# Kernel tuning notes

Measured on AMD Instinct MI355X. Metric: run time of the kernel, lower is better.

## Reference

```python
"""One inference step (prompt group + sample group) of a 2-layer hybrid decoder.

Each layer: x += W_o( sig(gA(h)) * Up_A(RWKV7(h)) + sig(gB(h)) * Up_B(Pool(h)) ), h = RMSNorm(x);
            x += W2 relu(W1 RMSNorm(x))^2 ; final RMSNorm.
All branch inputs and both gates come from ONE combined input projection of h.
Mixer A: RWKV-7 time mixing (8 heads x 64) with per-token recurrence.
Mixer B: multi-scale causal mean pooling (4 groups x 128, windows 2/4/8/16) minus the token.

Inputs:
  x_prompt    (BATCH, SEQ, D_MODEL)        positions 0..SEQ-1, empty past
  x_sample    (DEC_BATCH, DEC_SEQ, D_MODEL) positions PAST_LEN..PAST_LEN+DEC_SEQ-1
  state_shift (DEPTH, DEC_BATCH, D_SHIFT)   previous token's RWKV projection columns
  state_pool  (DEPTH, DEC_BATCH, POOL_BUF, D_POOL) last 15 pooling-branch input rows
  state_wkv   (DEPTH, DEC_BATCH, N_HEADS_A, HEAD_DIM, HEAD_DIM) RWKV-7 state [value, key]
  followed by the weights.
Output tuple:
  (y_prompt (BATCH, SEQ, D_MODEL), y_sample (DEC_BATCH, DEC_SEQ, D_MODEL),
   prompt_shift (DEPTH, BATCH, D_SHIFT), prompt_pool (DEPTH, BATCH, POOL_BUF, D_POOL),
   prompt_wkv (DEPTH, BATCH, N_HEADS_A, HEAD_DIM, HEAD_DIM),
   sample_shift (DEPTH, DEC_BATCH, D_SHIFT), sample_pool (DEPTH, DEC_BATCH, POOL_BUF, D_POOL),
   sample_wkv (DEPTH, DEC_BATCH, N_HEADS_A, HEAD_DIM, HEAD_DIM))
"""
import jax, jax.numpy as jnp
from jax import lax

D_MODEL = 1024
BATCH = 8
SEQ = 2048
DEPTH = 2
DEC_BATCH = 128
DEC_SEQ = 8
PAST_LEN = 16384

HEAD_DIM = 64
D_A = D_MODEL // 2
N_HEADS_A = D_A // HEAD_DIM
LORA_W = 64
LORA_A = 64
LORA_G = 128
D_SHIFT = 3 * D_A + LORA_W + LORA_A + LORA_G
D_POOL = D_MODEL - D_A
POOL_WINDOWS = (2, 4, 8, 16)
N_POOL_GROUPS = len(POOL_WINDOWS)
POOL_GD = D_POOL // N_POOL_GROUPS
POOL_BUF = max(POOL_WINDOWS) - 1
D_IN = D_SHIFT + D_POOL + 2 * D_MODEL
D_FF = 4 * D_MODEL
RMS_EPS = 1e-6
GN_EPS = HEAD_DIM * 1e-5
L2_EPS = 1e-12


def _rmsnorm(x, g):
    xf = x.astype(jnp.float32)
    y = xf * lax.rsqrt(jnp.mean(xf * xf, axis=-1, keepdims=True) + RMS_EPS)
    return (y * g.astype(jnp.float32)).astype(x.dtype)


def _wkv7_scan(r, w, k, v, a, b, s0):
    def step(s, inp):
        rt, wt, kt, vt, at, bt = inp
        sa = jnp.einsum('bhij,bhj->bhi', s, at)
        s = s * wt[:, :, None, :] + sa[..., None] * bt[:, :, None, :] + vt[..., None] * kt[:, :, None, :]
        y = jnp.einsum('bhij,bhj->bhi', s, rt)
        return s, y
    xs = (jnp.moveaxis(r, 1, 0), jnp.moveaxis(w, 1, 0), jnp.moveaxis(k, 1, 0),
          jnp.moveaxis(v, 1, 0), jnp.moveaxis(a, 1, 0), jnp.moveaxis(b, 1, 0))
    s_final, ys = lax.scan(step, s0, xs)
    return jnp.moveaxis(ys, 0, 1), s_final


def _mixer(h, shift_prev, pool_prev, wkv_prev, pos0,
           w_in, mu_shift, decay0, w_decay2, a0, w_a2, w_g2, k_k, k_a, r_k,
           ln_x_g, ln_x_b, w_a_up, w_pool, pool_scale, w_b_up, w_o):
    f32 = jnp.float32
    bsz, t_len, _ = h.shape
    z = h @ w_in
    z_rw = z[..., :D_SHIFT]
    u = z[..., D_SHIFT:D_SHIFT + D_POOL]
    gate_a = jax.nn.sigmoid(z[..., D_SHIFT + D_POOL:D_SHIFT + D_POOL + D_MODEL].astype(f32))
    gate_b = jax.nn.sigmoid(z[..., D_SHIFT + D_POOL + D_MODEL:].astype(f32))

    z_prev = jnp.concatenate([shift_prev[:, None, :].astype(z.dtype), z_rw[:, :-1]], axis=1)
    zs = (z_rw + (z_prev - z_rw) * mu_shift).astype(f32)
    o1, o2, o3 = D_A, 2 * D_A, 3 * D_A
    o4 = o3 + LORA_W
    o5 = o4 + LORA_A
    r = zs[..., :o1]
    k = zs[..., o1:o2]
    v = zs[..., o2:o3]
    lw = zs[..., o3:o4]
    la = zs[..., o4:o5]
    lg = zs[..., o5:]
    w_log = -jax.nn.softplus(-(decay0.astype(f32) + jnp.tanh(lw) @ w_decay2.astype(f32))) - 0.5
    decay = jnp.exp(-jnp.exp(w_log))
    a_in = jax.nn.sigmoid(a0.astype(f32) + la @ w_a2.astype(f32))
    g = jax.nn.sigmoid(lg) @ w_g2.astype(f32)
    hs = (bsz, t_len, N_HEADS_A, HEAD_DIM)
    kk = (k * k_k.astype(f32)).reshape(hs)
    kk = kk / jnp.maximum(jnp.sqrt(jnp.sum(kk * kk, axis=-1, keepdims=True)), L2_EPS)
    k = k * (1.0 + (a_in - 1.0) * k_a.astype(f32))
    rh = r.reshape(hs)
    kh = k.reshape(hs)
    vh = v.reshape(hs)
    ah = a_in.reshape(hs)
    y, wkv_new = _wkv7_scan(rh, decay.reshape(hs), kh, vh, -kk, kk * ah, wkv_prev.astype(f32))
    mu = jnp.mean(y, axis=-1, keepdims=True)
    var = jnp.mean(jnp.square(y - mu), axis=-1, keepdims=True)
    yn = ((y - mu) * lax.rsqrt(var + GN_EPS)).reshape(bsz, t_len, D_A)
    yn = yn * ln_x_g.astype(f32) + ln_x_b.astype(f32)
    bonus = (jnp.sum(rh * kh * r_k.astype(f32), axis=-1, keepdims=True) * vh).reshape(bsz, t_len, D_A)
    a_out = (((yn + bonus) * g).astype(h.dtype)) @ w_a_up

    full = jnp.concatenate([pool_prev.astype(u.dtype), u], axis=1)
    csum = lax.cumsum(full.astype(f32), axis=1)
    csum = jnp.concatenate([jnp.zeros_like(csum[:, :1]), csum], axis=1)
    pos = pos0 + jnp.arange(t_len)
    means = []
    for gi, win in enumerate(POOL_WINDOWS):
        sl = slice(gi * POOL_GD, (gi + 1) * POOL_GD)
        win_sum = (csum[:, POOL_BUF + 1:POOL_BUF + 1 + t_len, sl]
                   - csum[:, POOL_BUF + 1 - win:POOL_BUF + 1 - win + t_len, sl])
        cnt = jnp.minimum(pos + 1, win).astype(f32)[None, :, None]
        means.append(win_sum / cnt)
    p = (jnp.concatenate(means, axis=-1) - u.astype(f32)).astype(h.dtype)
    p = p.reshape(bsz, t_len, N_POOL_GROUPS, POOL_GD)
    p = jnp.einsum('btgc,gcd->btgd', p, w_pool).reshape(bsz, t_len, D_POOL) * pool_scale
    b_out = p @ w_b_up

    merged = (gate_a * a_out + gate_b * b_out).astype(h.dtype)
    out = merged @ w_o
    return out, z_rw[:, -1], full[:, -POOL_BUF:], wkv_new.astype(wkv_prev.dtype)


def _trunk(x, shift0, pool0, wkv0, pos0, norm1_g, norm2_g, final_norm_g, mixer_w, w_ff1, w_ff2):
    shifts, pools, wkvs = [], [], []
    for l in range(DEPTH):
        h = _rmsnorm(x, norm1_g[l])
        m, s_sh, s_pl, s_wk = _mixer(h, shift0[l], pool0[l], wkv0[l], pos0,
                                     *[wt[l] for wt in mixer_w])
        x = x + m
        h = _rmsnorm(x, norm2_g[l])
        x = x + jnp.square(jax.nn.relu(h @ w_ff1[l])) @ w_ff2[l]
        shifts.append(s_sh)
        pools.append(s_pl)
        wkvs.append(s_wk)
    return _rmsnorm(x, final_norm_g), jnp.stack(shifts), jnp.stack(pools), jnp.stack(wkvs)


def setup_inputs(seed: int = 0) -> dict:
    key = jax.random.key(seed)
    ks = jax.random.split(key, 32)

    def nrm(k, shape, scale):
        return jax.random.normal(k, shape, jnp.float32) * scale

    L = DEPTH
    return {
        'x_prompt': nrm(ks[0], (BATCH, SEQ, D_MODEL), 1.0),
        'x_sample': nrm(ks[1], (DEC_BATCH, DEC_SEQ, D_MODEL), 1.0),
        'state_shift': nrm(ks[2], (L, DEC_BATCH, D_SHIFT), 1.0),
        'state_pool': nrm(ks[3], (L, DEC_BATCH, POOL_BUF, D_POOL), 1.0),
        'state_wkv': nrm(ks[4], (L, DEC_BATCH, N_HEADS_A, HEAD_DIM, HEAD_DIM), 0.3),
        'norm1_g': 1.0 + nrm(ks[5], (L, D_MODEL), 0.05),
        'w_in': nrm(ks[6], (L, D_MODEL, D_IN), D_MODEL ** -0.5),
        'mu_shift': jax.random.uniform(ks[7], (L, D_SHIFT), jnp.float32, 0.1, 0.9),
        'decay0': -1.0 + nrm(ks[8], (L, D_A), 0.5),
        'w_decay2': nrm(ks[9], (L, LORA_W, D_A), 0.1 * LORA_W ** -0.5),
        'a0': nrm(ks[10], (L, D_A), 0.1),
        'w_a2': nrm(ks[11], (L, LORA_A, D_A), 0.5 * LORA_A ** -0.5),
        'w_g2': nrm(ks[12], (L, LORA_G, D_A), LORA_G ** -0.5),
        'k_k': 0.85 + nrm(ks[13], (L, D_A), 0.05),
        'k_a': 1.0 + nrm(ks[14], (L, D_A), 0.05),
        'r_k': nrm(ks[15], (L, N_HEADS_A, HEAD_DIM), 0.1),
        'ln_x_g': 1.0 + nrm(ks[16], (L, D_A), 0.05),
        'ln_x_b': nrm(ks[17], (L, D_A), 0.02),
        'w_a_up': nrm(ks[18], (L, D_A, D_MODEL), D_A ** -0.5),
        'w_pool': nrm(ks[19], (L, N_POOL_GROUPS, POOL_GD, POOL_GD), POOL_GD ** -0.5),
        'pool_scale': 1.0 + nrm(ks[20], (L, D_POOL), 0.1),
        'w_b_up': nrm(ks[21], (L, D_POOL, D_MODEL), D_POOL ** -0.5),
        'w_o': nrm(ks[22], (L, D_MODEL, D_MODEL), D_MODEL ** -0.5),
        'norm2_g': 1.0 + nrm(ks[23], (L, D_MODEL), 0.05),
        'w_ff1': nrm(ks[24], (L, D_MODEL, D_FF), D_MODEL ** -0.5),
        'w_ff2': nrm(ks[25], (L, D_FF, D_MODEL), D_FF ** -0.5),
        'final_norm_g': 1.0 + nrm(ks[26], (D_MODEL,), 0.05),
    }


def reference(x_prompt, x_sample, state_shift, state_pool, state_wkv,
              norm1_g, w_in, mu_shift, decay0, w_decay2, a0, w_a2, w_g2, k_k, k_a, r_k,
              ln_x_g, ln_x_b, w_a_up, w_pool, pool_scale, w_b_up, w_o,
              norm2_g, w_ff1, w_ff2, final_norm_g):
    mixer_w = (w_in, mu_shift, decay0, w_decay2, a0, w_a2, w_g2, k_k, k_a, r_k,
               ln_x_g, ln_x_b, w_a_up, w_pool, pool_scale, w_b_up, w_o)
    bsz = x_prompt.shape[0]
    shift_zero = jnp.zeros((DEPTH, bsz, D_SHIFT), state_shift.dtype)
    pool_zero = jnp.zeros((DEPTH, bsz, POOL_BUF, D_POOL), state_pool.dtype)
    wkv_zero = jnp.zeros((DEPTH, bsz, N_HEADS_A, HEAD_DIM, HEAD_DIM), state_wkv.dtype)
    y_prompt, p_shift, p_pool, p_wkv = _trunk(
        x_prompt, shift_zero, pool_zero, wkv_zero, 0,
        norm1_g, norm2_g, final_norm_g, mixer_w, w_ff1, w_ff2)
    y_sample, s_shift, s_pool, s_wkv = _trunk(
        x_sample, state_shift, state_pool, state_wkv, PAST_LEN,
        norm1_g, norm2_g, final_norm_g, mixer_w, w_ff1, w_ff2)
    return (y_prompt, y_sample, p_shift, p_pool, p_wkv, s_shift, s_pool, s_wkv)
```

## Files before the change

### kernel.hip

```cpp
#include <hip/hip_runtime.h>
#include <hip/hip_cooperative_groups.h>
#include <cstdio>
#include <cstddef>
namespace cg = cooperative_groups;

#ifndef MULTI_LAUNCH
#define MULTI_LAUNCH 0
#endif

#define LAS __attribute__((address_space(3)))
typedef unsigned short bf16_t;
typedef short bf16x8 __attribute__((ext_vector_type(8)));
typedef float f32x4 __attribute__((ext_vector_type(4)));
typedef float f32x2 __attribute__((ext_vector_type(2)));
typedef unsigned u32x4 __attribute__((ext_vector_type(4)));
typedef unsigned u32x2 __attribute__((ext_vector_type(2)));

constexpr int T_ALL = 17408, T_P = 16384, SEQ = 2048, DSEQ = 8, NB = 8, NSB = 128;
constexpr int DM = 1024, DIN = 4352, DSH = 1792, DA = 512, DFF = 4096;
constexpr int O_LORA = 1536, O_U = 1792, O_GA = 2304, O_GB = 3328;
constexpr int LDS_BYTES = 131072 + 16;

constexpr size_t OUT_Y = 0;
constexpr size_t OUT_PSHIFT = 17825792;
// ... 266 lines not shown
            }
    }
};
template <int MODE> struct EpiGate {
    static constexpr bool PERM = true;
    bf16_t* z;
    __device__ __forceinline__ void operator()(const f32x4 (&acc)[2][2][4][2], const Unit& u, int wr, int wc, int fr, int fq) const {
        const int row0 = u.pm * 256 + wr * 64 + fr, col0 = u.pn * 256 + wc * 32 + 8 * fq;
#pragma unroll
        for (int ai = 0; ai < 2; ++ai)
#pragma unroll
            for (int m = 0; m < 4; ++m) {
                bf16_t* rowp = z + (size_t)(row0 + ai * 128 + m * 16) * DIN + col0;
#pragma unroll
                for (int bj = 0; bj < 2; ++bj) {
                    const u32x4 gw = *(const u32x4*)(rowp + (MODE == 0 ? O_GB : O_GA) + bj * 128);
                    f32x4 g0, g1; unpack8(gw, g0, g1);
                    f32x4 v0, v1;
#pragma unroll
                    for (int j = 0; j < 4; ++j) { v0[j] = sigmoidf_(g0[j]) * acc[ai][bj][m][0][j]; v1[j] = sigmoidf_(g1[j]) * acc[ai][bj][m][1][j]; }
                    if (MODE == 1) { const u32x4 mw = *(const u32x4*)(rowp + bj * 128); f32x4 m0, m1; unpack8(mw, m0, m1); v0 += m0; v1 += m1; }
                    *(u32x4*)(rowp + bj * 128) = pack8(v0, v1); }
            }
    }
};
struct EpiMergePub {
    static constexpr bool PERM = true;
    bf16_t* z; unsigned* ready; int row_off, pm_off;
    __device__ __forceinline__ void operator()(const f32x4 (&acc)[2][2][4][2], const Unit& u, int wr, int wc, int fr, int fq) const {
        const __amdgpu_buffer_rsrc_t rsrc = __builtin_amdgcn_make_buffer_rsrc((void*)z, 0, T_ALL * DIN * 2, 0x00020000);
        const int row0 = row_off + u.pm * 256 + wr * 64 + fr, col0 = u.pn * 256 + wc * 32 + 8 * fq;
#pragma unroll
        for (int ai = 0; ai < 2; ++ai)
#pragma unroll
            for (int m = 0; m < 4; ++m) {
                const int row = row0 + ai * 128 + m * 16;
                const bf16_t* rowp = z + (size_t)row * DIN + col0;
#pragma unroll
                for (int bj = 0; bj < 2; ++bj) {
                    const u32x4 gw = *(const u32x4*)(rowp + O_GA + bj * 128);
                    f32x4 g0, g1; unpack8(gw, g0, g1);
                    f32x4 v0, v1;
#pragma unroll
                    for (int j = 0; j < 4; ++j) { v0[j] = sigmoidf_(g0[j]) * acc[ai][bj][m][0][j]; v1[j] = sigmoidf_(g1[j]) * acc[ai][bj][m][1][j]; }
                    const u32x4 mw = *(const u32x4*)(rowp + bj * 128); f32x4 m0, m1; unpack8(mw, m0, m1); v0 += m0; v1 += m1;
                    __builtin_amdgcn_raw_buffer_store_b128(pack8(v0, v1), rsrc, (unsigned)(((size_t)row * DIN + col0 + bj * 128) * 2), 0, 16  ); }
            }
        asm volatile("s_waitcnt vmcnt(0)" ::: "memory");
        if (fr == 0 && fq == 0) (void)__hip_atomic_fetch_add(ready + 64 * (pm_off + u.pm), 1u, __ATOMIC_RELAXED, __HIP_MEMORY_SCOPE_AGENT);
    }
};
struct EpiRes {
    static constexpr bool PERM = false;
    const float* xoldA; const float* xoldB;
    float* xf; bf16_t* xb; float* ssq;
    __device__ __forceinline__ void operator()(const f32x4 (&acc)[2][2][4][2], const Unit& u, int wr, int wc, int fr, int fq) const {
        const int row0 = u.pm * 256 + wr * 64 + fr, col0 = u.pn * 256 + wc * 32 + 4 * fq;
        const float* xo = (u.pm < 64) ? xoldA : (xoldB - (size_t)T_P * DM);
#pragma unroll
        for (int ai = 0; ai < 2; ++ai)
#pragma unroll
            for (int m = 0; m < 4; ++m) {
                const int row = row0 + ai * 128 + m * 16; const size_t ro = (size_t)row * DM + col0;
                float s = 0.f;
#pragma unroll
                for (int bj = 0; bj < 2; ++bj)
#pragma unroll
                    for (int n = 0; n < 2; ++n) {
                        const size_t o = ro + bj * 128 + n * 16;
                        const f32x4 xn = *(const f32x4*)(xo + o) + acc[ai][bj][m][n];
                        *(f32x4*)(xf + o) = xn;
                        u32x2 w; w.x = pk2(xn[0], xn[1]); w.y = pk2(xn[2], xn[3]); *(u32x2*)(xb + o) = w;
                        s += (xn[0] * xn[0] + xn[1] * xn[1]) + (xn[2] * xn[2] + xn[3] * xn[3]);
                    }
                s += __shfl_xor(s, 16); s += __shfl_xor(s, 32);
                if (fq == 0) ssq[(size_t)row * 16 + u.pn * 4 + wc] = s;
            }
    }
};

#define RAW_BARRIER() do { asm volatile("s_waitcnt lgkmcnt(0)" ::: "memory"); __builtin_amdgcn_s_barrier(); asm volatile("" ::: "memory"); } while (0)
__device__ void transpose_convert(const float* src, int K, int N, const float* gain, bf16_t* dst, float* tile  , int wg0 = 0, int wgn = 0) {
    int tid_ = threadIdx.x; asm volatile("" : "+v"(tid_));
    const int tid = tid_, ntn = N / 64, ntiles = (K / 64) * ntn, nwg = wgn > 0 ? wgn : (int)gridDim.x - wg0;
    if ((int)blockIdx.x < wg0 || (int)blockIdx.x >= wg0 + nwg) return;
    const int r = tid >> 4, c4 = (tid & 15) * 4, n = tid >> 3, k8 = (tid & 7) * 8;
    int t = (int)blockIdx.x - wg0;
    f32x4 v0, v1; float g0 = 1.f, g1 = 1.f;
    if (t < ntiles) { const int k0 = (t / ntn) * 64, n0 = (t % ntn) * 64;
        v0 = *(const f32x4*)(src + (size_t)(k0 + r) * N + n0 + c4); v1 = *(const f32x4*)(src + (size_t)(k0 + r + 32) * N + n0 + c4);
        if (gain) { g0 = gain[k0 + r]; g1 = gain[k0 + r + 32]; } }
    for (; t < ntiles; t += nwg) {
        const int k0 = (t / ntn) * 64, n0 = (t % ntn) * 64;
        tile[r * 65 + c4 + 0] = v0[0] * g0; tile[r * 65 + c4 + 1] = v0[1] * g0; tile[r * 65 + c4 + 2] = v0[2] * g0; tile[r * 65 + c4 + 3] = v0[3] * g0;
        tile[(r + 32) * 65 + c4 + 0] = v1[0] * g1; tile[(r + 32) * 65 + c4 + 1] = v1[1] * g1; tile[(r + 32) * 65 + c4 + 2] = v1[2] * g1; tile[(r + 32) * 65 + c4 + 3] = v1[3] * g1;
        const int tn = t + nwg;
        if (tn < ntiles) { const int k1 = (tn / ntn) * 64, n1 = (tn % ntn) * 64;
            v0 = *(const f32x4*)(src + (size_t)(k1 + r) * N + n1 + c4); v1 = *(const f32x4*)(src + (size_t)(k1 + r + 32) * N + n1 + c4);
            if (gain) { g0 = gain[k1 + r]; g1 = gain[k1 + r + 32]; } }
        RAW_BARRIER();
        { u32x4 w;
          w.x = pk2(tile[(k8 + 0) * 65 + n], tile[(k8 + 1) * 65 + n]); w.y = pk2(tile[(k8 + 2) * 65 + n], tile[(k8 + 3) * 65 + n]);
          w.z = pk2(tile[(k8 + 4) * 65 + n], tile[(k8 + 5) * 65 + n]); w.w = pk2(tile[(k8 + 6) * 65 + n], tile[(k8 + 7) * 65 + n]);
          *(u32x4*)(dst + (size_t)(n0 + n) * K + k0 + k8) = w; }
        RAW_BARRIER();
    }
}
__device__ void convert_lora_pool(int l, int wg0 = 0, int wgn = 0) {
    const int nwg_ = wgn > 0 ? wgn : (int)gridDim.x - wg0;
    if ((int)blockIdx.x < wg0 || (int)blockIdx.x >= wg0 + nwg_) return;
    const int gtid = ((int)blockIdx.x - wg0) * 512 + threadIdx.x, nth = nwg_ * 512;
    { const float* wd = KP(w_decay2) + (size_t)l * 64 * 512; const float* wa = KP(w_a2) + (size_t)l * 64 * 512; const float* wg = KP(w_g2) + (size_t)l * 128 * 512;
      bf16_t* LoraT = KP(LoraT);
      for (int i = gtid; i < 1536 * 256; i += nth) { const int n = i >> 8, k = i & 255; float v = 0.f;
        if (n < 512) { if (k < 64) v = wd[k * 512 + n]; }
        else if (n < 1024) { if (k >= 64 && k < 128) v = wa[(k - 64) * 512 + (n - 512)]; }
        else { if (k >= 128) v = wg[(k - 128) * 512 + (n - 1024)]; }
        LoraT[i] = f2bf(v); } }
    { const float* wp = KP(w_pool) + (size_t)l * 4 * 128 * 128; bf16_t* PoolT = KP(PoolT);
      for (int i = gtid; i < 512 * 512; i += nth) { const int n = i >> 9, k = i & 511; const int g = n >> 7, d = n & 127; float v = 0.f;
        if ((k >> 7) == g) v = wp[(g * 128 + (k & 127)) * 128 + d];
        PoolT[i] = f2bf(v); } }
}
__device__ void convert_rest(int l, float* tile) {
    transpose_convert(KP(w_b_up) + (size_t)l * 512 * DM, 512, DM, nullptr, KP(BupT), tile);
    transpose_convert(KP(w_a_up) + (size_t)l * 512 * DM, 512, DM, nullptr, KP(AupT), tile);
    transpose_convert(KP(w_o) + (size_t)l * DM * DM, DM, DM, nullptr, KP(WoT), tile);
    transpose_convert(KP(w_ff1) + (size_t)l * DM * DFF, DM, DFF, KP(norm2_g) + (size_t)l * DM, KP(Wff1T), tile);
    transpose_convert(KP(w_ff2) + (size_t)l * DFF * DM, DFF, DM, nullptr, KP(Wff2T), tile);
}

__device__ void phase_prologue(float* tile) {
    transpose_convert(KP(w_in), DM, DIN, KP(norm1_g), KP(WinT), tile);
    convert_lora_pool(0);
    const float* x_prompt = KP(x_prompt); const float* x_sample = KP(x_sample); bf16_t* xb = KP(xb); float* ssq = KP(ssq);
    const int lane = threadIdx.x & 63, gw = blockIdx.x * 8 + (threadIdx.x >> 6), nw = gridDim.x * 8;
    for (int row = gw; row < T_ALL; row += nw) {
        const float* xr = row < T_P ? x_prompt + (size_t)row * DM : x_sample + (size_t)(row - T_P) * DM;
        float s = 0.f;
#pragma unroll
        for (int i = 0; i < 4; ++i) { const int c = i * 256 + lane * 4; const f32x4 v = *(const f32x4*)(xr + c);
            s += (v[0] * v[0] + v[1] * v[1]) + (v[2] * v[2] + v[3] * v[3]);
            u32x2 w; w.x = pk2(v[0], v[1]); w.y = pk2(v[2], v[3]); *(u32x2*)(xb + (size_t)row * DM + c) = w; }
#pragma unroll
        for (int o = 32; o >= 1; o >>= 1) s += __shfl_xor(s, o);
        if (lane < 16) ssq[(size_t)row * 16 + lane] = lane == 0 ? s : 0.f;
    }
}

struct Tok { int is_s, seq, t; };
__device__ __forceinline__ Tok tok_decode(int tok) { Tok r; if (tok < T_P) { r.is_s = 0; r.seq = tok >> 11; r.t = tok & 2047; } else { r.is_s = 1; r.seq = (tok - T_P) >> 3; r.t = (tok - T_P) & 7; } return r; }

__device__ void phase_e1(int l) {
    const int gtid = blockIdx.x * 512 + threadIdx.x, nth = gridDim.x * 512;
    const bf16_t* z = KP(z); bf16_t* pbuf = KP(xb);
    bf16_t* Lb = KP(L);
    const float* mu = KP(mu_shift) + (size_t)l * DSH;
    const float* st_shift = KP(state_shift) + (size_t)l * NSB * DSH;
    const float* st_pool = KP(state_pool) + (size_t)l * NSB * 15 * 512;
    float* out = KP(out);
    for (int it = gtid; it < T_ALL * 32; it += nth) {
        const int tok = it >> 5, v = it & 31; const Tok tk = tok_decode(tok);
        const int c = O_LORA + v * 8; const bf16_t* zr = z + (size_t)tok * DIN + c;
        f32x4 x0, x1, p0, p1; unpack8(*(const u32x4*)zr, x0, x1);
        if (tk.t > 0) unpack8(*(const u32x4*)(zr - DIN), p0, p1);
        else if (tk.is_s) { const float* sp = st_shift + (size_t)tk.seq * DSH + c; p0 = *(const f32x4*)sp; p1 = *(const f32x4*)(sp + 4); }
        else { p0 = (f32x4){0.f, 0.f, 0.f, 0.f}; p1 = p0; }
        const f32x4 m0 = *(const f32x4*)(mu + c), m1 = *(const f32x4*)(mu + c + 4);
        x0 = x0 + (p0 - x0) * m0; x1 = x1 + (p1 - x1) * m1;
        if (v < 8) {
#pragma unroll
            for (int j = 0; j < 4; ++j) { x0[j] = tanhf_(x0[j]); x1[j] = tanhf_(x1[j]); } }
        else if (v >= 16) {
#pragma unroll
            for (int j = 0; j < 4; ++j) { x0[j] = sigmoidf_(x0[j]); x1[j] = sigmoidf_(x1[j]); } }
        *(u32x4*)(Lb + (size_t)tok * 256 + v * 8) = pack8(x0, x1);
    }
    for (int it = gtid; it < T_ALL * 64; it += nth) {
        const int gi = (it >> 6) & 3, tok = (it >> 8) * 4 + ((it >> 4) & 3), c = gi * 128 + (it & 15) * 8, win = 2 << gi; const Tok tk = tok_decode(tok);
        const bf16_t* zr = z + (size_t)tok * DIN + O_U + c;
        f32x4 u0, u1; unpack8(*(const u32x4*)zr, u0, u1);
        f32x4 s0 = u0, s1 = u1;
#define POOL_ROWS(W) { u32x4 rw[W - 1]; \
            _Pragma("unroll") for (int j = 1; j < W; ++j) rw[j - 1] = *(const u32x4*)(zr - (size_t)(tk.t - j >= 0 ? j : 0) * DIN); \
            _Pragma("unroll") for (int j = 1; j < W; ++j) { f32x4 a0, a1; unpack8(rw[j - 1], a0, a1); const float mk = (tk.t - j >= 0) ? 1.0f : 0.0f; s0 += a0 * mk; s1 += a1 * mk; } }
        if (gi == 0) POOL_ROWS(2) else if (gi == 1) POOL_ROWS(4) else if (gi == 2) POOL_ROWS(8) else POOL_ROWS(16)
#undef POOL_ROWS
        if (tk.is_s) {
            for (int j = tk.t + 1; j < win; ++j) { const float* sp = st_pool + ((size_t)tk.seq * 15 + (15 + tk.t - j)) * 512 + c; s0 += *(const f32x4*)sp; s1 += *(const f32x4*)(sp + 4); }
        }
        const int cnt = tk.is_s ? win : min(tk.t + 1, win);
        const float inv = 1.0f / (float)cnt;
        s0 = s0 * inv - u0; s1 = s1 * inv - u1;
        *(u32x4*)(pbuf + (size_t)tok * 512 + c) = pack8(s0, s1);
    }
    for (int i = gtid; i < (NB + NSB) * DSH; i += nth) {
        const int sq = i / DSH, c = i - sq * DSH;
        if (sq < NB) out[OUT_PSHIFT + ((size_t)l * NB + sq) * DSH + c] = bf2f(z[(size_t)(sq * SEQ + SEQ - 1) * DIN + c]);
        else { const int sb = sq - NB; out[OUT_SSHIFT + ((size_t)l * NSB + sb) * DSH + c] = bf2f(z[(size_t)(T_P + sb * DSEQ + DSEQ - 1) * DIN + c]); }
    }
    for (int i = gtid; i < (NB + NSB) * 15 * 512; i += nth) {
        const int sq = i / (15 * 512), r = (i / 512) % 15, c = i & 511;
        if (sq < NB) out[OUT_PPOOL + (((size_t)l * NB + sq) * 15 + r) * 512 + c] = bf2f(z[(size_t)(sq * SEQ + SEQ - 15 + r) * DIN + O_U + c]);
        else { const int sb = sq - NB; float v;
            if (r < 7) v = st_pool[((size_t)sb * 15 + (8 + r)) * 512 + c];
            else v = bf2f(z[(size_t)(T_P + sb * DSEQ + (r - 7)) * DIN + O_U + c]);
            out[OUT_SPOOL + (((size_t)l * NSB + sb) * 15 + r) * 512 + c] = v; }
    }
}

__device__ __forceinline__ f32x4 ld_bf4(const bf16_t* p) { const u32x2 w = *(const u32x2*)p; return (f32x4){bflo(w.x), bfhi(w.x), bflo(w.y), bfhi(w.y)}; }

__device__ void phase_e2(int l, int wg0) {
    if ((int)blockIdx.x < wg0) return;
    const int gtid = ((int)blockIdx.x - wg0) * 512 + threadIdx.x, nth = ((int)gridDim.x - wg0) * 512;
    const bf16_t* ybuf = KP(xb); bf16_t* ya = KP(xb) + (size_t)T_ALL * 512;
    const bf16_t* z = KP(z); const bf16_t* sc_g = KP(sc_g); const float* rkb = KP(rk);
    const float* mu = KP(mu_shift) + (size_t)l * DSH + 1024;
    const float* st_shift = KP(state_shift) + (size_t)l * NSB * DSH;
    const float* lng = KP(ln_x_g) + (size_t)l * 512; const float* lnb = KP(ln_x_b) + (size_t)l * 512;
    for (int it0 = gtid; it0 < T_ALL * 128; it0 += 2 * nth) {
        f32x4 y[2], v[2], vp[2], g[2], m4[2], lg[2], lb[2]; float rk[2]; int tokv[2], cv[2]; bool ok[2];
#pragma unroll
        for (int q = 0; q < 2; ++q) {
            const int it = it0 + q * nth; ok[q] = it < T_ALL * 128; const int itc = ok[q] ? it : it0;
            const int tok = itc >> 7, c = (itc & 127) * 4, h = c >> 6; const Tok tk = tok_decode(tok); tokv[q] = tok; cv[q] = c;
            y[q] = ld_bf4(ybuf + (size_t)tok * 512 + c);
            const bf16_t* zr = z + (size_t)tok * DIN + 1024 + c;
            v[q] = ld_bf4(zr);
            if (tk.t > 0) vp[q] = ld_bf4(zr - DIN);
            else if (tk.is_s) vp[q] = *(const f32x4*)(st_shift + (size_t)tk.seq * DSH + 1024 + c);
            else vp[q] = (f32x4){0.f, 0.f, 0.f, 0.f};
            m4[q] = *(const f32x4*)(mu + c); rk[q] = rkb[(size_t)tok * 8 + h];
            lg[q] = *(const f32x4*)(lng + c); lb[q] = *(const f32x4*)(lnb + c);
            g[q] = ld_bf4(sc_g + (size_t)tok * 512 + c);
        }
#pragma unroll
        for (int q = 0; q < 2; ++q) {
            f32x4 yy = y[q];
            const float mean = allsum16((yy[0] + yy[1]) + (yy[2] + yy[3])) * (1.0f / 64.0f);
            yy = yy - mean;
            const float var = allsum16((yy[0] * yy[0] + yy[1] * yy[1]) + (yy[2] * yy[2] + yy[3] * yy[3])) * (1.0f / 64.0f);
            const float rstd = rsqrtf(var + 64e-5f);
            const f32x4 vv = v[q] + (vp[q] - v[q]) * m4[q];
            const f32x4 o = ((yy * rstd) * lg[q] + lb[q] + vv * rk[q]) * g[q];
            u32x2 w; w.x = pk2(o[0], o[1]); w.y = pk2(o[2], o[3]);
            if (ok[q]) *(u32x2*)(ya + (size_t)tokv[q] * 512 + cv[q]) = w;
        }
    }
}

__device__ void phase_final() {
    float* out = KP(out); const float* ssq = KP(ssq); const float* fg = KP(final_g);
    const int lane = threadIdx.x & 63, gw = blockIdx.x * 8 + (threadIdx.x >> 6), nw = gridDim.x * 8;
    for (int row = gw; row < T_ALL; row += nw) {
        const float rs = row_rstd(ssq, row);
        float* xr = out + (size_t)row * DM;
#pragma unroll
        for (int i = 0; i < 4; ++i) { const int c = i * 256 + lane * 4; const f32x4 v = *(const f32x4*)(xr + c); const f32x4 g = *(const f32x4*)(fg + c);
            *(f32x4*)(xr + c) = v * rs * g; }
    }
}

constexpr int SC_TOKB = 1344;
constexpr int SC_CH = 48;
constexpr int SC_NCH = (SEQ + SC_CH - 1) / SC_CH;
constexpr int SC_BUFB = SC_CH * SC_TOKB;
constexpr int NJOBS = 256 + 4096;
struct Job { int is_s, seq, h, rs, tok0, nsteps, first, last; };
__device__ __forceinline__ Job job_decode(int J, int ci) {
    Job j;
    if (J < 256) { const int pair = J >> 2; j.is_s = 0; j.seq = pair >> 3; j.h = pair & 7; j.rs = J & 3; j.tok0 = j.seq * SEQ + ci * SC_CH; j.nsteps = (SEQ - ci * SC_CH) < SC_CH ? (SEQ - ci * SC_CH) : SC_CH; j.first = ci == 0; j.last = ci == SC_NCH - 1; }
    else { const int Js = J - 256, pair = Js >> 2; j.is_s = 1; j.seq = pair >> 3; j.h = pair & 7; j.rs = Js & 3; j.tok0 = T_P + j.seq * DSEQ; j.nsteps = 8; j.first = 1; j.last = 1; }
    return j;
}
struct ScanPtrs { const bf16_t *z, *sw, *sa; const float *st_shift, *mu, *k_k, *k_a, *r_k, *decay0, *a0; float* rk; };

struct LStage { u32x2 r, k, v, rp, kp, vp, sw, sa; f32x4 fr, fk, fv; };
__device__ __forceinline__ void scan_issue(const ScanPtrs& Q, int J, int ci, int ltid, LStage& L, int toff) {
    const Job jb = job_decode(J, ci);
    const int tt = (ltid >> 4) + toff, c = (ltid & 15) * 4;
    if (tt < jb.nsteps) {
        const int tok = jb.tok0 + tt; const int tseq = jb.is_s ? tt : ci * SC_CH + tt;
        const int gc = jb.h * 64 + c;
        const bf16_t* zr = Q.z + (size_t)tok * DIN + gc;
        L.r = *(const u32x2*)zr; L.k = *(const u32x2*)(zr + 512); L.v = *(const u32x2*)(zr + 1024);
        if (tseq > 0) { L.rp = *(const u32x2*)(zr - DIN); L.kp = *(const u32x2*)(zr - DIN + 512); L.vp = *(const u32x2*)(zr - DIN + 1024); }
        else if (jb.is_s) { const float* sp = Q.st_shift + (size_t)jb.seq * DSH + gc; L.fr = *(const f32x4*)sp; L.fk = *(const f32x4*)(sp + 512); L.fv = *(const f32x4*)(sp + 1024); }
        L.sw = *(const u32x2*)(Q.sw + (size_t)tok * 512 + gc); L.sa = *(const u32x2*)(Q.sa + (size_t)tok * 512 + gc);
    }
}
__device__ __forceinline__ f32x4 cv_bf4(const u32x2 w) { return (f32x4){bflo(w.x), bfhi(w.x), bflo(w.y), bfhi(w.y)}; }
__device__ __forceinline__ void scan_finish(const ScanPtrs& Q, int J, int ci, unsigned char* buf, int ltid, const LStage& L, int toff) {
    const Job jb = job_decode(J, ci);
    const int tt = (ltid >> 4) + toff, c = (ltid & 15) * 4;
    if (tt < jb.nsteps) {
        const int tok = jb.tok0 + tt; const int tseq = jb.is_s ? tt : ci * SC_CH + tt;
        const int gc = jb.h * 64 + c;
        f32x4 r = cv_bf4(L.r), k0 = cv_bf4(L.k), v = cv_bf4(L.v), rp, kp, vp;
        if (tseq > 0) { rp = cv_bf4(L.rp); kp = cv_bf4(L.kp); vp = cv_bf4(L.vp); }
        else if (jb.is_s) { rp = L.fr; kp = L.fk; vp = L.fv; }
        else { rp = (f32x4){0.f, 0.f, 0.f, 0.f}; kp = rp; vp = rp; }
        const float* mu = Q.mu + gc;
        r = r + (rp - r) * *(const f32x4*)mu; k0 = k0 + (kp - k0) * *(const f32x4*)(mu + 512); v = v + (vp - v) * *(const f32x4*)(mu + 1024);
        const f32x4 kk = k0 * *(const f32x4*)(Q.k_k + gc);
        const float ss = allsum16((kk[0] * kk[0] + kk[1] * kk[1]) + (kk[2] * kk[2] + kk[3] * kk[3]));
        const float inv = 1.0f / fmaxf(sqrtf(ss), 1e-12f);
        const f32x4 kkn = kk * inv;
        const f32x4 dw = cv_bf4(L.sw) + *(const f32x4*)(Q.decay0 + gc);
        const f32x4 da = cv_bf4(L.sa) + *(const f32x4*)(Q.a0 + gc);
        f32x4 dec, ain;
#pragma unroll
        for (int j = 0; j < 4; ++j) { dec[j] = __expf(-0.60653066f * sigmoidf_(dw[j])); ain[j] = sigmoidf_(da[j]); }
        const f32x4 ka = *(const f32x4*)(Q.k_a + gc);
        const f32x4 kf = k0 * (1.0f + (ain - 1.0f) * ka);
        const f32x4 rkw = *(const f32x4*)(Q.r_k + gc);
        const f32x4 pr = r * kf * rkw;
        const float rk = allsum16((pr[0] + pr[1]) + (pr[2] + pr[3]));
        unsigned char* tb = buf + tt * SC_TOKB + c * 4;
        *(f32x4*)(tb) = -kkn; *(f32x4*)(tb + 256) = dec; *(f32x4*)(tb + 512) = kkn * ain; *(f32x4*)(tb + 768) = kf; *(f32x4*)(tb + 1024) = r;
        if ((c >> 4) == jb.rs) *(f32x4*)(buf + tt * SC_TOKB + 1280 + (c & 15) * 4) = v;
        if (jb.rs == 0 && c == 0) Q.rk[(size_t)tok * 8 + jb.h] = rk;
    }
}
#define SC_BARRIER() do { asm volatile("s_waitcnt lgkmcnt(0)" ::: "memory"); __builtin_amdgcn_s_barrier(); asm volatile("" ::: "memory"); } while (0)
#define SC_ADV(J_, c_) do { if ((J_) < NJOBS) { if (++(c_) >= ((J_) < 256 ? SC_NCH : 1)) { (J_) += G; (c_) = 0; } } } while (0)

__device__ void phase_scan(int l, unsigned char* lds) {
    int tid_ = threadIdx.x; asm volatile("" : "+v"(tid_));
    const int tid = tid_, wid = tid >> 6, lane = tid & 63, G = gridDim.x;
    const bool loader = wid >= 4;
    if (!loader) __builtin_amdgcn_s_setprio(3);
    ScanPtrs Q;
    Q.z = KP(z); Q.sw = KP(xb) + (size_t)T_ALL * 512; Q.sa = KP(sc_a); Q.st_shift = KP(state_shift) + (size_t)l * NSB * DSH; Q.mu = KP(mu_shift) + (size_t)l * DSH;
    Q.k_k = KP(k_k) + (size_t)l * 512; Q.k_a = KP(k_a) + (size_t)l * 512; Q.r_k = KP(r_k) + (size_t)l * 512; Q.decay0 = KP(decay0) + (size_t)l * 512; Q.a0 = KP(a0) + (size_t)l * 512; Q.rk = KP(rk);
    bf16_t* ybuf = KP(xb);
    const float* st_wkv = KP(state_wkv); float* out = KP(out);
    int J = blockIdx.x, ci = 0, it = 0;
    int Ji = J, cis = 0;
    int Jg = J, cg_ = 0;
    LStage L, L2, L3;
    f32x2 s01 = (f32x2){0.f, 0.f}, s23 = s01;
    f32x4 s_pref = (f32x4){0.f, 0.f, 0.f, 0.f};
    if (!loader && J >= 256 && J < NJOBS) { const Job j0 = job_decode(J, 0); s_pref = *(const f32x4*)(st_wkv + (((((size_t)l * NSB + j0.seq) * 8 + j0.h) * 64 + j0.rs * 16 + (wid * 4 + (lane >> 4))) * 64 + (lane & 15) * 4)); }
#define SC_ISSUE3(J_, c_) do { scan_issue(Q, J_, c_, tid - 256, L, 0); scan_issue(Q, J_, c_, tid - 256, L2, 16); scan_issue(Q, J_, c_, tid - 256, L3, 32); } while (0)
#define SC_FINISH3(J_, c_, b_) do { scan_finish(Q, J_, c_, b_, tid - 256, L, 0); scan_finish(Q, J_, c_, b_, tid - 256, L2, 16); scan_finish(Q, J_, c_, b_, tid - 256, L3, 32); } while (0)
    if (loader) {
        if (Ji < NJOBS) { SC_ISSUE3(Ji, cis); SC_FINISH3(Ji, cis, lds); }
        SC_ADV(Ji, cis); SC_ADV(Jg, cg_);
        if (Ji < NJOBS) SC_ISSUE3(Ji, cis);
        SC_ADV(Ji, cis);
    }
    SC_BARRIER();
    while (J < NJOBS) {
        int Jn = J, cn = ci; SC_ADV(Jn, cn);
        const unsigned char* buf = lds + (it & 1) * SC_BUFB;
        if (loader) {
            if (Jg < NJOBS) SC_FINISH3(Jg, cg_, lds + ((it + 1) & 1) * SC_BUFB);
            SC_ADV(Jg, cg_);
            if (Ji < NJOBS) SC_ISSUE3(Ji, cis);
            SC_ADV(Ji, cis);
        } else {
            const Job jb = job_decode(J, ci);
            const int rl = wid * 4 + (lane >> 4), row = jb.rs * 16 + rl, c0 = (lane & 15) * 4;
            const size_t sidx = ((((size_t)l * (jb.is_s ? NSB : NB) + jb.seq) * 8 + jb.h) * 64 + row) * 64 + c0;
            if (jb.first) { s01 = (f32x2){0.f, 0.f}; s23 = s01;
                if (jb.is_s) { asm volatile("" ::: "memory");
                    s01 = (f32x2){s_pref[0], s_pref[1]}; s23 = (f32x2){s_pref[2], s_pref[3]}; } }
            if (Jn < NJOBS && Jn >= 256 && cn == 0 && Jn != J) { const Job jn = job_decode(Jn, 0);
                s_pref = *(const f32x4*)(st_wkv + (((((size_t)l * NSB + jn.seq) * 8 + jn.h) * 64 + jn.rs * 16 + rl) * 64 + c0)); }
            float yreg0 = 0.f, yreg1 = 0.f, yreg2 = 0.f;
            for (int t8 = 0; t8 < (jb.nsteps < 16 ? jb.nsteps : 16); t8 += 4) {
#pragma unroll
                for (int u = 0; u < 4; ++u) {
                    const int tt = t8 + u;
                    const unsigned char* tb = buf + tt * SC_TOKB + c0 * 4;
                    const f32x4 a = *(const f32x4*)(tb), w = *(const f32x4*)(tb + 256), b = *(const f32x4*)(tb + 512), k = *(const f32x4*)(tb + 768), r = *(const f32x4*)(tb + 1024);
                    const float v = *(const float*)(buf + tt * SC_TOKB + 1280 + rl * 4);
                    const f32x2 a01 = (f32x2){a[0], a[1]}, a23 = (f32x2){a[2], a[3]}, w01 = (f32x2){w[0], w[1]}, w23 = (f32x2){w[2], w[3]}, b01 = (f32x2){b[0], b[1]}, b23 = (f32x2){b[2], b[3]};
                    const f32x2 k01 = (f32x2){k[0], k[1]}, k23 = (f32x2){k[2], k[3]}, r01 = (f32x2){r[0], r[1]}, r23 = (f32x2){r[2], r[3]};
                    const f32x2 pa = s01 * a01 + s23 * a23;
                    const float sa = allsum16(pa.x + pa.y);
                    const f32x2 kv01 = k01 * v, kv23 = k23 * v;
                    s01 = s01 * w01 + (b01 * sa + kv01); s23 = s23 * w23 + (b23 * sa + kv23);
                    const f32x2 py = s01 * r01 + s23 * r23;
                    const float y = allsum16(py.x + py.y);
                    if ((lane & 15) == (tt & 15)) yreg0 = y;
                }
            }
            for (int t8 = 16; t8 < (jb.nsteps < 32 ? jb.nsteps : 32); t8 += 4) {
#pragma unroll
                for (int u = 0; u < 4; ++u) {
                    const int tt = t8 + u;
                    const unsigned char* tb = buf + tt * SC_TOKB + c0 * 4;
                    const f32x4 a = *(const f32x4*)(tb), w = *(const f32x4*)(tb + 256), b = *(const f32x4*)(tb + 512), k = *(const f32x4*)(tb + 768), r = *(const f32x4*)(tb + 1024);
                    const float v = *(const float*)(buf + tt * SC_TOKB + 1280 + rl * 4);
                    const f32x2 a01 = (f32x2){a[0], a[1]}, a23 = (f32x2){a[2], a[3]}, w01 = (f32x2){w[0], w[1]}, w23 = (f32x2){w[2], w[3]}, b01 = (f32x2){b[0], b[1]}, b23 = (f32x2){b[2], b[3]};
                    const f32x2 k01 = (f32x2){k[0], k[1]}, k23 = (f32x2){k[2], k[3]}, r01 = (f32x2){r[0], r[1]}, r23 = (f32x2){r[2], r[3]};
                    const f32x2 pa = s01 * a01 + s23 * a23;
                    const float sa = allsum16(pa.x + pa.y);
                    const f32x2 kv01 = k01 * v, kv23 = k23 * v;
                    s01 = s01 * w01 + (b01 * sa + kv01); s23 = s23 * w23 + (b23 * sa + kv23);
                    const f32x2 py = s01 * r01 + s23 * r23;
                    const float y = allsum16(py.x + py.y);
                    if ((lane & 15) == (tt & 15)) yreg1 = y;
                }
            }
            for (int t8 = 32; t8 < (jb.nsteps < 48 ? jb.nsteps : 48); t8 += 4) {
#pragma unroll
                for (int u = 0; u < 4; ++u) {
                    const int tt = t8 + u;
                    const unsigned char* tb = buf + tt * SC_TOKB + c0 * 4;
                    const f32x4 a = *(const f32x4*)(tb), w = *(const f32x4*)(tb + 256), b = *(const f32x4*)(tb + 512), k = *(const f32x4*)(tb + 768), r = *(const f32x4*)(tb + 1024);
                    const float v = *(const float*)(buf + tt * SC_TOKB + 1280 + rl * 4);
                    const f32x2 a01 = (f32x2){a[0], a[1]}, a23 = (f32x2){a[2], a[3]}, w01 = (f32x2){w[0], w[1]}, w23 = (f32x2){w[2], w[3]}, b01 = (f32x2){b[0], b[1]}, b23 = (f32x2){b[2], b[3]};
                    const f32x2 k01 = (f32x2){k[0], k[1]}, k23 = (f32x2){k[2], k[3]}, r01 = (f32x2){r[0], r[1]}, r23 = (f32x2){r[2], r[3]};
                    const f32x2 pa = s01 * a01 + s23 * a23;
                    const float sa = allsum16(pa.x + pa.y);
                    const f32x2 kv01 = k01 * v, kv23 = k23 * v;
                    s01 = s01 * w01 + (b01 * sa + kv01); s23 = s23 * w23 + (b23 * sa + kv23);
                    const f32x2 py = s01 * r01 + s23 * r23;
                    const float y = allsum16(py.x + py.y);
                    if ((lane & 15) == (tt & 15)) yreg2 = y;
                }
            }
            if ((lane & 15) < jb.nsteps) ybuf[(size_t)(jb.tok0 + (lane & 15)) * 512 + jb.h * 64 + row] = f2bf(yreg0);
            if (16 + (lane & 15) < jb.nsteps) ybuf[(size_t)(jb.tok0 + 16 + (lane & 15)) * 512 + jb.h * 64 + row] = f2bf(yreg1);
            if (32 + (lane & 15) < jb.nsteps) ybuf[(size_t)(jb.tok0 + 32 + (lane & 15)) * 512 + jb.h * 64 + row] = f2bf(yreg2);
            if (jb.last) *(f32x4*)(out + (jb.is_s ? OUT_SWKV : OUT_PWKV) + sidx) = (f32x4){s01.x, s01.y, s23.x, s23.y};
        }
        SC_BARRIER();
        J = Jn; ci = cn; ++it;
    }
    __builtin_amdgcn_s_setprio(0);
    __syncthreads();
}

#define XB_TMO      128
#define XB_XCNT(j)  (256  + 64 * (j))
#define XB_XSUB(j)  (1280 + 64 * (j))
#define XB_XGEN(j)  (2304 + 64 * (j))
#define XB_TOP      3328
#define XB_TOPGEN   3392
#define XCD_BAR_WORDS 3456
#define XB_SPIN_CAP (1u << 18)
__device__ __forceinline__ unsigned xb_ld(unsigned* p)              { return __hip_atomic_load(p, __ATOMIC_RELAXED, __HIP_MEMORY_SCOPE_AGENT); }
__device__ __forceinline__ unsigned xb_add(unsigned* p, unsigned v) { return __hip_atomic_fetch_add(p, v, __ATOMIC_RELAXED, __HIP_MEMORY_SCOPE_AGENT); }
__device__ __forceinline__ unsigned xb_xcc_id() { return (unsigned)__builtin_amdgcn_s_getreg((3 << 11) | 20) & 0xFu; }
#define XB_SPIN(cond, bar) do { unsigned _sp = 0; while (cond) { __builtin_amdgcn_s_sleep(1); \
    if ((++_sp & 255u) == 0u) { if (xb_ld(&(bar)[XB_TMO])) break; if (_sp > XB_SPIN_CAP) { atomicAdd(&(bar)[XB_TMO], 1u); break; } } } } while (0)
struct XcdBarrier { unsigned* bar; unsigned x; volatile LAS unsigned* st; };
__device__ __forceinline__ XcdBarrier xcd_barrier_post(unsigned* bar, volatile LAS unsigned* st) {
    XcdBarrier b; b.bar = bar; b.x = xb_xcc_id(); b.st = st;
    if (threadIdx.x == 0) (void)xb_add(&bar[XB_XCNT(b.x)], 1u);
    return b;
}
__device__ __forceinline__ void xcd_barrier_complete(unsigned* bar, unsigned x, unsigned& nloc, unsigned& nx) {
    const unsigned G = gridDim.x * gridDim.y * gridDim.z;
    unsigned sum, cnt, mine, sp = 0u;
    for (;;) {
        sum = 0u; cnt = 0u; mine = 0u;
#pragma unroll
        for (unsigned j = 0; j < 16; ++j) { const unsigned c = xb_ld(&bar[XB_XCNT(j)]); sum += c; cnt += (c > 0u) ? 1u : 0u; mine = (j == x) ? c : mine; }
        if (sum == G) break;
        __builtin_amdgcn_s_sleep(1);
        if ((++sp & 255u) == 0u) { if (xb_ld(&bar[XB_TMO])) break; if (sp > XB_SPIN_CAP) { atomicAdd(&bar[XB_TMO], 1u); break; } }
    }
    nloc = mine > 0u ? mine : 1u; nx = cnt > 0u ? cnt : 1u;
}
__device__ __forceinline__ void xcd_barrier(const XcdBarrier& b) {
    asm volatile("s_waitcnt vmcnt(0)" ::: "memory");
    __syncthreads();
    if (threadIdx.x == 0) {
        unsigned* bar = b.bar;
        __builtin_amdgcn_s_waitcnt(0);
        unsigned nloc = b.st[0], nx = b.st[1];
        if (nloc == 0u) { xcd_barrier_complete(bar, b.x, nloc, nx); b.st[0] = nloc; b.st[1] = nx; }
        const unsigned old = xb_add(&bar[XB_XSUB(b.x)], 1u);
        const unsigned gen = old / nloc;
        if (old + 1u == (gen + 1u) * nloc) {
            __builtin_amdgcn_fence(__ATOMIC_RELEASE, "agent");
            asm volatile("s_waitcnt vmcnt(0)" ::: "memory");
            const unsigned og = xb_add(&bar[XB_TOP], 1u);
            const unsigned tg = og / nx;
            if (og + 1u == (tg + 1u) * nx) xb_add(&bar[XB_TOPGEN], 1u);
            else XB_SPIN(xb_ld(&bar[XB_TOPGEN]) == tg, bar);
            __builtin_amdgcn_fence(__ATOMIC_ACQUIRE, "agent");
            xb_add(&bar[XB_XGEN(b.x)], 1u);
            asm volatile("s_waitcnt vmcnt(0)" ::: "memory");
        } else {
            XB_SPIN(xb_ld(&bar[XB_XGEN(b.x)]) == gen, bar);
            __builtin_amdgcn_fence(__ATOMIC_ACQUIRE, "agent");
            asm volatile("s_waitcnt vmcnt(0)" ::: "memory");
        }
    }
    __syncthreads();
}

struct EpiPartial {
    static constexpr bool PERM = false;
    float* part;
    __device__ __forceinline__ void operator()(const f32x4 (&acc)[2][2][4][2], const Unit& u, int wr, int wc, int fr, int fq) const {
        const int row0 = u.pm * 256 + wr * 64 + fr, col0 = u.pn * 256 + wc * 32 + 4 * fq;
#pragma unroll
        for (int ai = 0; ai < 2; ++ai)
#pragma unroll
            for (int m = 0; m < 4; ++m) { float* rowp = part + (size_t)(row0 + ai * 128 + m * 16) * DM + col0;
#pragma unroll
                for (int bj = 0; bj < 2; ++bj)
#pragma unroll
                    for (int n = 0; n < 2; ++n) *(f32x4*)(rowp + bj * 128 + n * 16) = acc[ai][bj][m][n]; }
    }
};
__device__ __forceinline__ void sample_splitk(LAS unsigned char* lds, const bf16_t* A, int lda, const bf16_t* Bt, int Ktot, const float* xold, float* xf_s, bf16_t* xb_s, float* ssq_s, float* part, unsigned* cnt, int cbase = 0, const unsigned* ready = nullptr, unsigned need = 0u, int npan = 0) {
    int G = gridDim.x, c = ((int)blockIdx.x - cbase + (int)gridDim.x) % (int)gridDim.x; asm volatile("" : "+s"(G), "+s"(c));
    const int Kq = Ktot >> 2;
    pg8::StaticOrder S;
#pragma unroll 1
    for (int kq = 0; kq < 4; ++kq) {
        pg8::Gemm g{A + (size_t)kq * Kq, Bt + (size_t)kq * Kq, 1024, DM, Kq, lda, Ktot};
        S.init(1024, DM, G, (c - 16 * kq + G) % G);
        EpiPartial E{part + (size_t)kq * 1024 * DM};
        pg8::gemm_phase(lds, g, S, E, ready, need, npan);
    }
    if (c < 64) {
        const int kq = c >> 4; Unit u; S.init(1024, DM, G, c & 15); S.next(0, u);
        unsigned* ctr = cnt + 64 * u.pm;
        asm volatile("s_waitcnt vmcnt(0)" ::: "memory");
        __syncthreads();
        if (threadIdx.x == 0) {
            __builtin_amdgcn_fence(__ATOMIC_RELEASE, "agent");
            asm volatile("s_waitcnt vmcnt(0)" ::: "memory");
            (void)__hip_atomic_fetch_add(ctr, 1u, __ATOMIC_RELAXED, __HIP_MEMORY_SCOPE_AGENT);
            unsigned sp = 0;
            while (__hip_atomic_load(ctr, __ATOMIC_RELAXED, __HIP_MEMORY_SCOPE_AGENT) < 16u) { __builtin_amdgcn_s_sleep(1); if (++sp > (1u << 22)) break; }
            __builtin_amdgcn_fence(__ATOMIC_ACQUIRE, "agent");
            asm volatile("s_waitcnt vmcnt(0)" ::: "memory");
        }
        __syncthreads();
        const int lane = threadIdx.x & 63, wv = threadIdx.x >> 6;
        const int rbase = u.pm * 256 + (kq * 4 + u.pn) * 16 + wv * 2;
#pragma unroll
        for (int rr = 0; rr < 2; ++rr) {
            const int row = rbase + rr; float sq = 0.f;
#pragma unroll
            for (int i = 0; i < 4; ++i) {
                const size_t o = (size_t)row * DM + i * 256 + lane * 4;
                f32x4 v = *(const f32x4*)(xold + o);
#pragma unroll
                for (int q = 0; q < 4; ++q) v += *(const f32x4*)(part + (size_t)q * 1024 * DM + o);
                *(f32x4*)(xf_s + o) = v;
                u32x2 w; w.x = pk2(v[0], v[1]); w.y = pk2(v[2], v[3]); *(u32x2*)(xb_s + o) = w;
                sq += (v[0] * v[0] + v[1] * v[1]) + (v[2] * v[2] + v[3] * v[3]);
            }
#pragma unroll
            for (int o = 32; o >= 1; o >>= 1) sq += __shfl_xor(sq, o);
            if (lane < 16) ssq_s[(size_t)row * 16 + lane] = lane == 0 ? sq : 0.f;
        }
    }
}

__device__ __forceinline__ void run_phase(int type, int l, unsigned char* shm) {
    LAS unsigned char* lds = (LAS unsigned char*)shm;
    pg8::StaticOrder S;
    int G = gridDim.x, c = blockIdx.x; asm volatile("" : "+s"(G), "+s"(c));
    if (type == 0) { phase_prologue((float*)shm); }
    else if (type == 1) {
        pg8::Gemm g{KP(xb), KP(WinT), T_ALL, DIN, DM, DM, DM}; S.init(T_ALL, DIN, G, c);
        EpiNormBf16<0> E{KP(z), DIN, KP(ssq)}; pg8::gemm_phase(lds, g, S, E);
        { const int w0 = (68 * 17) % G;
          if (l == 1) transpose_convert(KP(w_ff2) + (size_t)DFF * DM, DFF, DM, nullptr, KP(Wff2T), (float*)shm, w0);
          else { transpose_convert(KP(w_b_up), 512, DM, nullptr, KP(BupT), (float*)shm, w0);
                 transpose_convert(KP(w_a_up), 512, DM, nullptr, KP(AupT), (float*)shm, w0);
                 transpose_convert(KP(w_o), DM, DM, nullptr, KP(WoT), (float*)shm, w0);
                 transpose_convert(KP(w_ff1), DM, DFF, KP(norm2_g), KP(Wff1T), (float*)shm, w0); } }
    } else if (type == 2) {
        phase_e1(l);
    } else if (type == 3) {
        { pg8::Gemm g{KP(L), KP(LoraT), T_ALL, 1536, 256, 256, 256}; S.init(T_ALL, 1536, G, c);
          EpiLora E{KP(xb) + (size_t)T_ALL * 512, KP(sc_a), KP(sc_g)}; pg8::gemm_phase(lds, g, S, E); }
        { pg8::Gemm g{KP(xb), KP(PoolT), T_ALL, 512, 512, 512, 512}; S.init(T_ALL, 512, G, (c + 136) % G);
// ... 124 lines not shown
```

Measured before the change: 2.277 ms.

## Triple-buffer scan staging with smaller chunks and XCD-aware block permutation

```diff
diff --git a/kernel.hip b/kernel.hip
--- a/kernel.hip
+++ b/kernel.hip
@@ -442,7 +442,8 @@
 __device__ __forceinline__ Tok tok_decode(int tok) { Tok r; if (tok < T_P) { r.is_s = 0; r.seq = tok >> 11; r.t = tok & 2047; } else { r.is_s = 1; r.seq = (tok - T_P) >> 3; r.t = (tok - T_P) & 7; } return r; }
 
 __device__ void phase_e1(int l) {
-    const int gtid = blockIdx.x * 512 + threadIdx.x, nth = gridDim.x * 512;
+    const int G_ = gridDim.x, bperm = (G_ % 8 == 0) ? (int)(blockIdx.x % 8) * (G_ / 8) + (int)(blockIdx.x / 8) : (int)blockIdx.x;
+    const int gtid = bperm * 512 + threadIdx.x, nth = gridDim.x * 512;
     const bf16_t* z = KP(z); bf16_t* pbuf = KP(xb);
     bf16_t* Lb = KP(L);
     const float* mu = KP(mu_shift) + (size_t)l * DSH;
@@ -553,14 +554,13 @@
 }
 
 constexpr int SC_TOKB = 1344;
-constexpr int SC_CH = 48;
-constexpr int SC_NCH = (SEQ + SC_CH - 1) / SC_CH;
+constexpr int SC_CH = 32;
 constexpr int SC_BUFB = SC_CH * SC_TOKB;
 constexpr int NJOBS = 256 + 4096;
 struct Job { int is_s, seq, h, rs, tok0, nsteps, first, last; };
 __device__ __forceinline__ Job job_decode(int J, int ci) {
     Job j;
-    if (J < 256) { const int pair = J >> 2; j.is_s = 0; j.seq = pair >> 3; j.h = pair & 7; j.rs = J & 3; j.tok0 = j.seq * SEQ + ci * SC_CH; j.nsteps = (SEQ - ci * SC_CH) < SC_CH ? (SEQ - ci * SC_CH) : SC_CH; j.first = ci == 0; j.last = ci == SC_NCH - 1; }
+    if (J < 256) { const int pair = J >> 2; j.is_s = 0; j.seq = pair >> 3; j.h = pair & 7; j.rs = J & 3; j.tok0 = j.seq * SEQ + ci * SC_CH; j.nsteps = SC_CH; j.first = ci == 0; j.last = ci == SEQ / SC_CH - 1; }
     else { const int Js = J - 256, pair = Js >> 2; j.is_s = 1; j.seq = pair >> 3; j.h = pair & 7; j.rs = Js & 3; j.tok0 = T_P + j.seq * DSEQ; j.nsteps = 8; j.first = 1; j.last = 1; }
     return j;
 }
@@ -614,7 +614,7 @@
     }
 }
 #define SC_BARRIER() do { asm volatile("s_waitcnt lgkmcnt(0)" ::: "memory"); __builtin_amdgcn_s_barrier(); asm volatile("" ::: "memory"); } while (0)
-#define SC_ADV(J_, c_) do { if ((J_) < NJOBS) { if (++(c_) >= ((J_) < 256 ? SC_NCH : 1)) { (J_) += G; (c_) = 0; } } } while (0)
+#define SC_ADV(J_, c_) do { if ((J_) < NJOBS) { if (++(c_) >= ((J_) < 256 ? SEQ / SC_CH : 1)) { (J_) += G; (c_) = 0; } } } while (0)
 
 __device__ void phase_scan(int l, unsigned char* lds) {
     int tid_ = threadIdx.x; asm volatile("" : "+v"(tid_));
@@ -626,29 +626,30 @@
     Q.k_k = KP(k_k) + (size_t)l * 512; Q.k_a = KP(k_a) + (size_t)l * 512; Q.r_k = KP(r_k) + (size_t)l * 512; Q.decay0 = KP(decay0) + (size_t)l * 512; Q.a0 = KP(a0) + (size_t)l * 512; Q.rk = KP(rk);
     bf16_t* ybuf = KP(xb);
     const float* st_wkv = KP(state_wkv); float* out = KP(out);
-    int J = blockIdx.x, ci = 0, it = 0;
+    int J = (G % 8 == 0) ? (int)(blockIdx.x % 8) * (G / 8) + (int)(blockIdx.x / 8) : (int)blockIdx.x, ci = 0, it = 0;
     int Ji = J, cis = 0;
     int Jg = J, cg_ = 0;
-    LStage L, L2, L3;
+    LStage L, L2;
     f32x2 s01 = (f32x2){0.f, 0.f}, s23 = s01;
     f32x4 s_pref = (f32x4){0.f, 0.f, 0.f, 0.f};
     if (!loader && J >= 256 && J < NJOBS) { const Job j0 = job_decode(J, 0); s_pref = *(const f32x4*)(st_wkv + (((((size_t)l * NSB + j0.seq) * 8 + j0.h) * 64 + j0.rs * 16 + (wid * 4 + (lane >> 4))) * 64 + (lane & 15) * 4)); }
-#define SC_ISSUE3(J_, c_) do { scan_issue(Q, J_, c_, tid - 256, L, 0); scan_issue(Q, J_, c_, tid - 256, L2, 16); scan_issue(Q, J_, c_, tid - 256, L3, 32); } while (0)
-#define SC_FINISH3(J_, c_, b_) do { scan_finish(Q, J_, c_, b_, tid - 256, L, 0); scan_finish(Q, J_, c_, b_, tid - 256, L2, 16); scan_finish(Q, J_, c_, b_, tid - 256, L3, 32); } while (0)
     if (loader) {
-        if (Ji < NJOBS) { SC_ISSUE3(Ji, cis); SC_FINISH3(Ji, cis, lds); }
-        SC_ADV(Ji, cis); SC_ADV(Jg, cg_);
-        if (Ji < NJOBS) SC_ISSUE3(Ji, cis);
+#pragma unroll 1
+        for (int d = 0; d < 2; ++d) {
+            if (Ji < NJOBS) { scan_issue(Q, Ji, cis, tid - 256, L, 0); scan_issue(Q, Ji, cis, tid - 256, L2, 16); scan_finish(Q, Ji, cis, lds + d * SC_BUFB, tid - 256, L, 0); scan_finish(Q, Ji, cis, lds + d * SC_BUFB, tid - 256, L2, 16); }
+            SC_ADV(Ji, cis); SC_ADV(Jg, cg_);
+        }
+        if (Ji < NJOBS) { scan_issue(Q, Ji, cis, tid - 256, L, 0); scan_issue(Q, Ji, cis, tid - 256, L2, 16); }
         SC_ADV(Ji, cis);
     }
     SC_BARRIER();
     while (J < NJOBS) {
         int Jn = J, cn = ci; SC_ADV(Jn, cn);
-        const unsigned char* buf = lds + (it & 1) * SC_BUFB;
+        const unsigned char* buf = lds + (it % 3) * SC_BUFB;
         if (loader) {
-            if (Jg < NJOBS) SC_FINISH3(Jg, cg_, lds + ((it + 1) & 1) * SC_BUFB);
+            if (Jg < NJOBS) { scan_finish(Q, Jg, cg_, lds + ((it + 2) % 3) * SC_BUFB, tid - 256, L, 0); scan_finish(Q, Jg, cg_, lds + ((it + 2) % 3) * SC_BUFB, tid - 256, L2, 16); }
             SC_ADV(Jg, cg_);
-            if (Ji < NJOBS) SC_ISSUE3(Ji, cis);
+            if (Ji < NJOBS) { scan_issue(Q, Ji, cis, tid - 256, L, 0); scan_issue(Q, Ji, cis, tid - 256, L2, 16); }
             SC_ADV(Ji, cis);
         } else {
             const Job jb = job_decode(J, ci);
@@ -659,7 +660,7 @@
                     s01 = (f32x2){s_pref[0], s_pref[1]}; s23 = (f32x2){s_pref[2], s_pref[3]}; } }
             if (Jn < NJOBS && Jn >= 256 && cn == 0 && Jn != J) { const Job jn = job_decode(Jn, 0);
                 s_pref = *(const f32x4*)(st_wkv + (((((size_t)l * NSB + jn.seq) * 8 + jn.h) * 64 + jn.rs * 16 + rl) * 64 + c0)); }
-            float yreg0 = 0.f, yreg1 = 0.f, yreg2 = 0.f;
+            float yreg0 = 0.f, yreg1 = 0.f;
             for (int t8 = 0; t8 < (jb.nsteps < 16 ? jb.nsteps : 16); t8 += 4) {
 #pragma unroll
                 for (int u = 0; u < 4; ++u) {
@@ -696,27 +697,8 @@
                     if ((lane & 15) == (tt & 15)) yreg1 = y;
                 }
             }
-            for (int t8 = 32; t8 < (jb.nsteps < 48 ? jb.nsteps : 48); t8 += 4) {
-#pragma unroll
-                for (int u = 0; u < 4; ++u) {
-                    const int tt = t8 + u;
-                    const unsigned char* tb = buf + tt * SC_TOKB + c0 * 4;
-                    const f32x4 a = *(const f32x4*)(tb), w = *(const f32x4*)(tb + 256), b = *(const f32x4*)(tb + 512), k = *(const f32x4*)(tb + 768), r = *(const f32x4*)(tb + 1024);
-                    const float v = *(const float*)(buf + tt * SC_TOKB + 1280 + rl * 4);
-                    const f32x2 a01 = (f32x2){a[0], a[1]}, a23 = (f32x2){a[2], a[3]}, w01 = (f32x2){w[0], w[1]}, w23 = (f32x2){w[2], w[3]}, b01 = (f32x2){b[0], b[1]}, b23 = (f32x2){b[2], b[3]};
-                    const f32x2 k01 = (f32x2){k[0], k[1]}, k23 = (f32x2){k[2], k[3]}, r01 = (f32x2){r[0], r[1]}, r23 = (f32x2){r[2], r[3]};
-                    const f32x2 pa = s01 * a01 + s23 * a23;
-                    const float sa = allsum16(pa.x + pa.y);
-                    const f32x2 kv01 = k01 * v, kv23 = k23 * v;
-                    s01 = s01 * w01 + (b01 * sa + kv01); s23 = s23 * w23 + (b23 * sa + kv23);
-                    const f32x2 py = s01 * r01 + s23 * r23;
-                    const float y = allsum16(py.x + py.y);
-                    if ((lane & 15) == (tt & 15)) yreg2 = y;
-                }
-            }
             if ((lane & 15) < jb.nsteps) ybuf[(size_t)(jb.tok0 + (lane & 15)) * 512 + jb.h * 64 + row] = f2bf(yreg0);
             if (16 + (lane & 15) < jb.nsteps) ybuf[(size_t)(jb.tok0 + 16 + (lane & 15)) * 512 + jb.h * 64 + row] = f2bf(yreg1);
-            if (32 + (lane & 15) < jb.nsteps) ybuf[(size_t)(jb.tok0 + 32 + (lane & 15)) * 512 + jb.h * 64 + row] = f2bf(yreg2);
             if (jb.last) *(f32x4*)(out + (jb.is_s ? OUT_SWKV : OUT_PWKV) + sidx) = (f32x4){s01.x, s01.y, s23.x, s23.y};
         }
         SC_BARRIER();
```

Result: no change. 2.269 ms (-0.4%).
